# Kernel tuning notes

Measured on AMD Instinct MI355X. Metric: run time of the kernel, lower is better.

## Reference

```python
import jax, jax.numpy as jnp
from jax import lax
import numpy as np

D_MODEL = 2048
BATCH = 4
SEQ = 4096
DEPTH = 4

GRID_W = 64
CTX_LEN = 256
MLA_HEADS = 8
MLA_Q_LORA = 512
MLA_KV_LORA = 256
MLA_NOPE = 128
MLA_ROPE = 64
MLA_V = 128
NA_HEADS = 16
NA_HEAD_DIM = 64
NA_WIN_ROWS = 8
NA_WIN_COLS = 16
LRU_WIDTH = 1024
LRU_BLOCKS = 16
LRU_BLOCK = LRU_WIDTH // LRU_BLOCKS
LRU_C = 8.0
CONV_WIDTH = 4
N_BRANCH = 3
BRANCH_W = 1024
ROPE_BASE = 10000.0
EPS = 1e-6
Q_BLOCK = 128
N_MIX = MLA_Q_LORA + MLA_KV_LORA + MLA_ROPE + 3 * NA_HEADS * NA_HEAD_DIM + LRU_WIDTH
N_GATE = N_BRANCH * BRANCH_W + N_BRANCH * D_MODEL
N_IN = N_MIX + N_GATE


def rms_norm(x, g):
    x32 = x.astype(jnp.float32)
    y = x32 * lax.rsqrt(jnp.mean(x32 * x32, axis=-1, keepdims=True) + EPS)
    return (y * g.astype(jnp.float32)).astype(x.dtype)


def rope_half(x, ang):
    n = x.shape[-1] // 2
    x1, x2 = x[..., :n], x[..., n:]
    cos = jnp.cos(ang).astype(x.dtype)
    sin = jnp.sin(ang).astype(x.dtype)
    return jnp.concatenate([x1 * cos - x2 * sin, x1 * sin + x2 * cos], axis=-1)


def axial_rope_angles(n_tokens, dim):
    t = jnp.arange(n_tokens)
    row = (t // GRID_W).astype(jnp.float32)
    col = (t % GRID_W).astype(jnp.float32)
    half = dim // 2
    inv = 1.0 / (ROPE_BASE ** (jnp.arange(0, half, 2, dtype=jnp.float32) / half))
    return row[:, None] * inv, col[:, None] * inv


def axial_rope(x, ang_row, ang_col):
    half = x.shape[-1] // 2
    return jnp.concatenate([rope_half(x[..., :half], ang_row), rope_half(x[..., half:], ang_col)], axis=-1)


def mla_branch(p_q, p_kv, p_kr, n_ctx, q_norm_g, kv_norm_g, w_uq, w_ukv, need_ctx):
    B, T, _ = p_q.shape
    S = T - n_ctx
    q = (rms_norm(p_q, q_norm_g) @ w_uq).reshape(B, T, MLA_HEADS, MLA_NOPE + MLA_ROPE)
    kv = (rms_norm(p_kv, kv_norm_g) @ w_ukv).reshape(B, T, MLA_HEADS, MLA_NOPE + MLA_V)
    q_nope, q_rope = q[..., :MLA_NOPE], q[..., MLA_NOPE:]
    k_nope, v = kv[..., :MLA_NOPE], kv[..., MLA_NOPE:]
    ang_r, ang_c = axial_rope_angles(S, MLA_ROPE)
    k_rope = jnp.concatenate([p_kr[:, :n_ctx], axial_rope(p_kr[:, n_ctx:], ang_r, ang_c)], axis=1)
    q_rope_lat = axial_rope(q_rope[:, n_ctx:], ang_r[:, None], ang_c[:, None])
    scale = (MLA_NOPE + MLA_ROPE) ** -0.5

    def attend(qn, qr, kn, kr, vv):
        s = jnp.einsum('bqhd,bkhd->bhqk', qn, kn) + jnp.einsum('bqhr,bkr->bhqk', qr, kr)
        p = jax.nn.softmax(s.astype(jnp.float32) * scale, axis=-1).astype(vv.dtype)
        return jnp.einsum('bhqk,bkhv->bqhv', p, vv)

    n_blk = S // Q_BLOCK
    qn_blk = q_nope[:, n_ctx:].reshape(B, n_blk, Q_BLOCK, MLA_HEADS, MLA_NOPE).transpose(1, 0, 2, 3, 4)
    qr_blk = q_rope_lat.reshape(B, n_blk, Q_BLOCK, MLA_HEADS, MLA_ROPE).transpose(1, 0, 2, 3, 4)
    o = lax.map(lambda qb: attend(qb[0], qb[1], k_nope, k_rope, v), (qn_blk, qr_blk))
    o_lat = o.transpose(1, 0, 2, 3, 4).reshape(B, S, MLA_HEADS * MLA_V)
    o_ctx = None
    if need_ctx:
        o_ctx = attend(q_nope[:, :n_ctx], q_rope[:, :n_ctx], k_nope[:, :n_ctx],
                       k_rope[:, :n_ctx], v[:, :n_ctx]).reshape(B, n_ctx, MLA_HEADS * MLA_V)
    return o_lat, o_ctx


def na_branch(p_q, p_k, p_v, n_ctx, rel_bias, need_ctx):
    B, T, _ = p_q.shape
    S = T - n_ctx
    rows = S // GRID_W
    kr = min(NA_WIN_ROWS, rows)
    kc = NA_WIN_COLS
    H, d = NA_HEADS, NA_HEAD_DIM
    q = p_q.reshape(B, T, H, d)
    k = p_k.reshape(B, T, H, d)
    v = p_v.reshape(B, T, H, d)
    q_ctx, k_ctx, v_ctx = q[:, :n_ctx], k[:, :n_ctx], v[:, :n_ctx]
    q_grid = q[:, n_ctx:].reshape(B, rows, GRID_W, H, d)
    k_grid = k[:, n_ctx:].reshape(B, rows, GRID_W, H, d)
    v_grid = v[:, n_ctx:].reshape(B, rows, GRID_W, H, d)
    cols = np.arange(GRID_W)
    col_start = np.clip(cols - kc // 2, 0, GRID_W - kc)
    col_idx = col_start[:, None] + np.arange(kc)[None, :]
    dc_idx = col_idx - cols[:, None] + (NA_WIN_COLS - 1)
    bias_c = rel_bias[:, :, dc_idx]
    scale = d ** -0.5

    def row_step(i):
        r0 = jnp.clip(i - kr // 2, 0, rows - kr)
        q_row = lax.dynamic_index_in_dim(q_grid, i, axis=1, keepdims=False)
        k_rows = lax.dynamic_slice_in_dim(k_grid, r0, kr, axis=1)
        v_rows = lax.dynamic_slice_in_dim(v_grid, r0, kr, axis=1)
        k_win = k_rows[:, :, col_idx]
        v_win = v_rows[:, :, col_idx]
        dr_idx = r0 + jnp.arange(kr) - i + (NA_WIN_ROWS - 1)
        bias = jnp.take(bias_c, dr_idx, axis=1).transpose(0, 2, 1, 3)
        s_loc = (jnp.einsum('bjhd,brjchd->bhjrc', q_row, k_win).astype(jnp.float32) * scale
                 + bias.astype(jnp.float32)[None])
        s_loc = s_loc.reshape(B, H, GRID_W, kr * kc)
        s_ctx = jnp.einsum('bjhd,bkhd->bhjk', q_row, k_ctx).astype(jnp.float32) * scale
        p = jax.nn.softmax(jnp.concatenate([s_loc, s_ctx], axis=-1), axis=-1).astype(v.dtype)
        p_loc = p[..., :kr * kc].reshape(B, H, GRID_W, kr, kc)
        p_ctx = p[..., kr * kc:]
        return (jnp.einsum('bhjrc,brjchd->bjhd', p_loc, v_win)
                + jnp.einsum('bhjk,bkhd->bjhd', p_ctx, v_ctx))

    o = lax.map(row_step, jnp.arange(rows))
    o_lat = o.transpose(1, 0, 2, 3, 4).reshape(B, S, H * d)
    o_ctx = None
    if need_ctx:
        s = jnp.einsum('bqhd,bkhd->bhqk', q_ctx, k_ctx).astype(jnp.float32) * scale
        p = jax.nn.softmax(s, axis=-1).astype(v.dtype)
        o_ctx = jnp.einsum('bhqk,bkhd->bqhd', p, v_ctx).reshape(B, n_ctx, H * d)
    return o_lat, o_ctx


def depthwise_conv_centred(x, w, b):
    L = x.shape[1]
    left = CONV_WIDTH // 2
    right = CONV_WIDTH - 1 - left
    xp = jnp.pad(x, ((0, 0), (left, right), (0, 0)))
    y = b
    for tap in range(CONV_WIDTH):
        y = y + xp[:, tap:tap + L] * w[tap]
    return y


def linear_combine(e1, e2):
    a1, b1 = e1
    a2, b2 = e2
    return a1 * a2, a2 * b1 + b2


def rglru_scan(x, w_gate, b_gate, lam, h0, reverse):
    B, L, W = x.shape
    x32 = x.astype(jnp.float32)
    xb = x32.reshape(B, L, LRU_BLOCKS, LRU_BLOCK)
    g = (jnp.einsum('blnk,nkj->blnj', xb, w_gate.astype(jnp.float32))
         + b_gate.astype(jnp.float32).reshape(LRU_BLOCKS, 2 * LRU_BLOCK))
    r = jax.nn.sigmoid(g[..., :LRU_BLOCK]).reshape(B, L, W)
    i_g = jax.nn.sigmoid(g[..., LRU_BLOCK:]).reshape(B, L, W)
    log_a = -LRU_C * r * jax.nn.softplus(-lam.astype(jnp.float32))
    a = jnp.exp(log_a)
    u = jnp.sqrt(jnp.maximum(-jnp.expm1(2.0 * log_a), 0.0)) * (i_g * x32)
    edge = -1 if reverse else 0
    u = u.at[:, edge].add(a[:, edge] * h0)
    _, h = lax.associative_scan(linear_combine, (a, u), reverse=reverse, axis=1)
    return h


def rglru_branch(p_x, n_ctx, conv_w, conv_b, w_gate, b_gate, lam, need_ctx):
    B = p_x.shape[0]
    xc = depthwise_conv_centred(p_x[:, :n_ctx], conv_w, conv_b)
    xl = depthwise_conv_centred(p_x[:, n_ctx:], conv_w, conv_b)
    zero = jnp.zeros((B, LRU_WIDTH), jnp.float32)
    hc_f = rglru_scan(xc, w_gate[0], b_gate[0], lam[0], zero, False)
    hc_b = rglru_scan(xc, w_gate[1], b_gate[1], lam[1], zero, True)
    hl_f = rglru_scan(xl, w_gate[0], b_gate[0], lam[0], hc_f[:, -1], False)
    hl_b = rglru_scan(xl, w_gate[1], b_gate[1], lam[1], hc_b[:, 0], True)
    o_lat = (hl_f + hl_b).astype(p_x.dtype)
    o_ctx = (hc_f + hc_b).astype(p_x.dtype) if need_ctx else None
    return o_lat, o_ctx


def merge_branches(o_a, o_b, o_c, pg, w_branch, w_out):
    B, L, _ = o_a.shape
    o = jnp.stack([o_a, o_b, o_c], axis=2)
    gp = pg[..., :N_BRANCH * BRANCH_W].reshape(B, L, N_BRANCH, BRANCH_W)
    mg = pg[..., N_BRANCH * BRANCH_W:].reshape(B, L, N_BRANCH, D_MODEL)
    y = jnp.einsum('blnw,nwd->blnd', o * jax.nn.silu(gp), w_branch)
    return jnp.sum(jax.nn.sigmoid(mg) * y, axis=2) @ w_out


def hybrid_mixer(h_lat, h_ctx, w_in, q_norm_g, kv_norm_g, w_uq, w_ukv, rel_bias,
                 conv_w, conv_b, lru_w_gate, lru_b_gate, lru_lambda, w_branch, w_out, need_ctx):
    n_ctx = h_ctx.shape[1]
    h_all = jnp.concatenate([h_ctx, h_lat], axis=1)
    p = h_all @ w_in[:, :N_MIX]
    na_w = NA_HEADS * NA_HEAD_DIM
    o0 = MLA_Q_LORA
    o1 = o0 + MLA_KV_LORA
    o2 = o1 + MLA_ROPE
    o3 = o2 + na_w
    o4 = o3 + na_w
    o5 = o4 + na_w
    p_q, p_kv, p_kr, na_q, na_k, na_v, p_x = jnp.split(p, [o0, o1, o2, o3, o4, o5], axis=-1)
    a_lat, a_ctx = mla_branch(p_q, p_kv, p_kr, n_ctx, q_norm_g, kv_norm_g, w_uq, w_ukv, need_ctx)
    b_lat, b_ctx = na_branch(na_q, na_k, na_v, n_ctx, rel_bias, need_ctx)
    c_lat, c_ctx = rglru_branch(p_x, n_ctx, conv_w, conv_b, lru_w_gate, lru_b_gate, lru_lambda, need_ctx)
    w_g = w_in[:, N_MIX:]
    y_lat = merge_branches(a_lat, b_lat, c_lat, h_lat @ w_g, w_branch, w_out)
    y_ctx = None
    if need_ctx:
        y_ctx = merge_branches(a_ctx, b_ctx, c_ctx, h_ctx @ w_g, w_branch, w_out)
    return y_lat, y_ctx


def setup_inputs(seed: int = 0) -> dict:
    key = jax.random.key(seed)
    ks = jax.random.split(key, 24)
    f32 = jnp.float32

    def nrm(k, shape, scale):
        return jax.random.normal(k, shape, f32) * scale

    u = jax.random.uniform(ks[15], (DEPTH, 2, LRU_WIDTH), f32, minval=0.9, maxval=0.999)
    a0 = u ** (1.0 / LRU_C)
    lru_lambda = jnp.log(a0) - jnp.log1p(-a0)
    return {
        "x": nrm(ks[0], (BATCH, SEQ, D_MODEL), 1.0),
        "c": nrm(ks[1], (BATCH, D_MODEL), 1.0),
        "ctx": nrm(ks[2], (BATCH, CTX_LEN, D_MODEL), 1.0),
        "c_ctx": nrm(ks[3], (D_MODEL,), 1.0),
        "ada_w": nrm(ks[4], (DEPTH, D_MODEL, 3 * D_MODEL), 0.01),
        "ada_b": nrm(ks[5], (DEPTH, 3 * D_MODEL), 0.02),
        "norm_g": 1.0 + nrm(ks[6], (DEPTH, D_MODEL), 0.02),
# ... rest of the reference not shown
```

## Files before the change

### kernel.hip

```cpp
#include <hip/hip_runtime.h>
#include <hip/hip_cooperative_groups.h>
#include <cstdio>
#include <cstdint>
namespace cg = cooperative_groups;

typedef unsigned short bf16_t;
typedef short bf16x8 __attribute__((ext_vector_type(8)));
typedef float f32x4 __attribute__((ext_vector_type(4)));
typedef float f32x16 __attribute__((ext_vector_type(16)));
typedef unsigned u32x4 __attribute__((ext_vector_type(4)));
typedef unsigned u32x2 __attribute__((ext_vector_type(2)));
#define LAS __attribute__((address_space(3)))

constexpr int DM = 2048, NB = 4, SEQ = 4096, NCTXT = 256, DEPTH = 4;
constexpr int NLAT = NB * SEQ, NCTX = NB * NCTXT, MROWS = NLAT + NCTX;
constexpr int NMIX = 4928, NMIXP = 5120, NGP = 3072, NMG = 6144, NINP = NMIXP + NGP + NMG, NIN = 14144;
constexpr int O_KR = 768, O_NAQ = 832, O_NAK = 1856, O_NAV = 2880, O_PX = 3904;
constexpr float EPS = 1e-6f, LOG2E = 1.4426950408889634f;
constexpr float C_MLA = 0.07216878364870322f * LOG2E;
constexpr float C_NA = 0.125f * LOG2E;
constexpr int NCHUNK = 68;

constexpr size_t al256(size_t x) { return (x + 255) / 256 * 256; }
constexpr size_t WS_WIN = 0;
// ... 414 lines not shown
    qkt(pA0, pA1, K_lds, KR_lds, qr, r32, hi); partialSM(pA0, pA1, m_reg, mnA, alA);
    SLOAD(1);
    asm volatile("s_waitcnt vmcnt(0)" ::: "memory"); SWRITE(1); __syncthreads();
    for (int j = 1; j + 1 < NT; j += 2) {
        SBAR(); qkt(pB0, pB1, K_lds + SHM_K, KR_lds + SHM_KR, qr, r32, hi);
        finishSM(pA0, pA1, alA, l_reg, pa0, pa1, pa2, pa3); SBAR();
        SLOAD(j + 1); SBAR();
        pv_d0(o, vb0, pa0, pa1, pa2, pa3); partialSM(pB0, pB1, m_reg, mnB, alB);
        __syncthreads(); asm volatile("s_waitcnt vmcnt(0)" ::: "memory"); SWRITE(0);
        RESC(alB); __syncthreads();
        SBAR(); qkt(pA0, pA1, K_lds, KR_lds, qr, r32, hi);
        finishSM(pB0, pB1, alB, l_reg, pa0, pa1, pa2, pa3); SBAR();
        SLOAD(j + 2); SBAR();
        pv_d0(o, vb0 + SHM_V, pa0, pa1, pa2, pa3); partialSM(pA0, pA1, m_reg, mnA, alA);
        __syncthreads(); asm volatile("s_waitcnt vmcnt(0)" ::: "memory"); SWRITE(1);
        RESC(alA); __syncthreads();
    }
    SBAR(); qkt(pB0, pB1, K_lds + SHM_K, KR_lds + SHM_KR, qr, r32, hi);
    finishSM(pA0, pA1, alA, l_reg, pa0, pa1, pa2, pa3); SBAR();
    pv_d0(o, vb0, pa0, pa1, pa2, pa3); partialSM(pB0, pB1, m_reg, mnB, alB);
    __syncthreads(); RESC(alB);
    finishSM(pB0, pB1, alB, l_reg, pa0, pa1, pa2, pa3); SBAR();
    pv_d0(o, vb0 + SHM_V, pa0, pa1, pa2, pa3);
    if (hi == 0) li_l[r32] = l_reg; asm volatile("s_waitcnt lgkmcnt(0)" ::: "memory");
    const int orow0 = qrow0 + wid * 32;
#pragma unroll
    for (int r = 0; r < 16; ++r) { const int orow = orow0 + crow(r, hi); const float rl = __builtin_amdgcn_rcpf(li_l[crow(r, hi)]);
#pragma unroll
        for (int d0 = 0; d0 < 4; ++d0) { const size_t idx = (size_t)orow * 3072 + h * 128 + d0 * 32 + r32;
            const float v = o[d0][r] * rl * bf1(GP[idx]); O[idx] = (bf16_t)(cvt_pk(v, 0.f) & 0xffffu); } }
    __syncthreads();
#undef TROW
#undef SLOAD
#undef SWRITE
#undef RESC
}
}

__device__ __forceinline__ void na_item(const bf16_t* __restrict__ PMIX, const bf16_t* __restrict__ GP, bf16_t* __restrict__ O, const float* __restrict__ bias, int item, int lane, LAS unsigned char* wl) {
    const int q = lane & 31, hi = lane >> 5;
    const bool lat = item < 8192;
    int b, h, gi = 0, jh = 0, qrow;
    if (lat) { b = item >> 11; h = (item >> 7) & 15; gi = (item >> 1) & 63; jh = item & 1; qrow = b * 4096 + gi * 64 + jh * 32 + q; }
    else { const int it = item - 8192; b = it >> 7; h = (it >> 3) & 15; qrow = NLAT + b * 256 + (it & 7) * 32 + q; }
    const int j = jh * 32 + q;
    const int c0 = min(max(j - 8, 0), 48), r0 = min(max(gi - 4, 0), 56);
    const bf16_t* qp = PMIX + (size_t)qrow * NMIXP + O_NAQ + h * 64 + hi * 8;
    bf16x8 qf[4];
#pragma unroll
    for (int ks = 0; ks < 4; ++ks) qf[ks] = *reinterpret_cast<const bf16x8*>(qp + ks * 16);
    f32x16 oT0 = {}, oT1 = {}; float m = -1e30f, l = 0.f;
    const int ntiles = lat ? 24 : 8;
    const float* bh = bias + h * (15 * 31);
    bf16x8 kf[4]; u32x4 vv[4];
#define NA_TROW(t_) ((lat && (t_) < 16) ? (b * 4096 + (r0 + ((t_) >> 1)) * 64 + ((t_) & 1) * 32) : (NLAT + b * 256 + (lat ? (t_) - 16 : (t_)) * 32))
#define NA_LOAD(KF, VV, t_) do { const int kr0_ = NA_TROW(t_); const bf16_t* kp_ = PMIX + (size_t)(kr0_ + q) * NMIXP + O_NAK + h * 64 + hi * 8; \
        _Pragma("unroll") for (int ks = 0; ks < 4; ++ks) KF[ks] = *reinterpret_cast<const bf16x8*>(kp_ + ks * 16); \
        const bf16_t* vp_ = PMIX + (size_t)(kr0_ + (lane >> 1)) * NMIXP + O_NAV + h * 64 + (lane & 1) * 32; \
        _Pragma("unroll") for (int c = 0; c < 4; ++c) VV[c] = *reinterpret_cast<const u32x4*>(vp_ + c * 8); } while (0)
    NA_LOAD(kf, vv, 0);
    for (int t = 0; t < ntiles; ++t) {
        int kr = 0, kblk = 0; const bool local = lat && t < 16;
        if (local) { kr = t >> 1; kblk = t & 1; }
        bf16x8 kfn[4]; u32x4 vvn[4];
        { const int tn = (t + 1 < ntiles) ? t + 1 : t; NA_LOAD(kfn, vvn, tn); }
        f32x16 p = {};
#pragma unroll
        for (int ks = 0; ks < 4; ++ks) p = __builtin_amdgcn_mfma_f32_32x32x16_bf16(kf[ks], qf[ks], p, 0, 0, 0);
#pragma unroll
        for (int c = 0; c < 4; ++c) *(LAS u32x4*)(wl + (lane >> 1) * 144 + (lane & 1) * 64 + c * 16) = vv[c];
        if (local) {
            const float* brow = bh + (r0 + kr - gi + 7) * 31 + 15 - j;
#pragma unroll
            for (int r = 0; r < 16; ++r) { const int kc = kblk * 32 + crow(r, hi); const bool valid = (kc >= c0) && (kc < c0 + 16);
                const float bv = valid ? brow[kc] : 0.f; p[r] = valid ? fmaf(bv, LOG2E, p[r]) : -INFINITY; }
        }
        float tmax = p[0];
#pragma unroll
        for (int r = 1; r < 16; ++r) tmax = fmaxf(tmax, p[r]);
        tmax = fmaxf(tmax, shx(tmax, lane, 32));
        const float mn = fmaxf(m, tmax), alpha = __builtin_amdgcn_exp2f(m - mn); m = mn;
        float ps = 0.f;
#pragma unroll
        for (int r = 0; r < 16; ++r) { p[r] = __builtin_amdgcn_exp2f(p[r] - mn); ps += p[r]; }
        l = l * alpha + ps;
#pragma unroll
        for (int r = 0; r < 16; ++r) { oT0[r] *= alpha; oT1[r] *= alpha; }
        asm volatile("s_waitcnt lgkmcnt(0)" ::: "memory"); __builtin_amdgcn_wave_barrier();
#pragma unroll
        for (int ks = 0; ks < 2; ++ks) {
            u32x4 pw; pw.x = cvt_pk(p[8 * ks + 0], p[8 * ks + 1]); pw.y = cvt_pk(p[8 * ks + 2], p[8 * ks + 3]); pw.z = cvt_pk(p[8 * ks + 4], p[8 * ks + 5]); pw.w = cvt_pk(p[8 * ks + 6], p[8 * ks + 7]);
            const bf16x8 pf = *reinterpret_cast<bf16x8*>(&pw);
#pragma unroll
            for (int db = 0; db < 2; ++db) {
                bf16x8 vf;
#pragma unroll
                for (int jj = 0; jj < 8; ++jj) { const int key = 16 * ks + 8 * (jj >> 2) + 4 * hi + (jj & 3); vf[jj] = *(const LAS short*)(wl + key * 144 + (32 * db + q) * 2); }
                if (db == 0) oT0 = __builtin_amdgcn_mfma_f32_32x32x16_bf16(vf, pf, oT0, 0, 0, 0);
                else oT1 = __builtin_amdgcn_mfma_f32_32x32x16_bf16(vf, pf, oT1, 0, 0, 0);
            }
        }
        asm volatile("s_waitcnt lgkmcnt(0)" ::: "memory"); __builtin_amdgcn_wave_barrier();
#pragma unroll
        for (int i4 = 0; i4 < 4; ++i4) { kf[i4] = kfn[i4]; vv[i4] = vvn[i4]; }
    }
#undef NA_TROW
#undef NA_LOAD
    const float inv = __builtin_amdgcn_rcpf(l + shx(l, lane, 32));
    const size_t ob = (size_t)qrow * 3072 + 1024 + h * 64;
#pragma unroll
    for (int db = 0; db < 2; ++db)
#pragma unroll
        for (int g = 0; g < 4; ++g) {
            const int d = 32 * db + 8 * g + 4 * hi;
            const u32x2 gw = *reinterpret_cast<const u32x2*>(GP + ob + d);
            float v0, v1, v2, v3;
            if (db == 0) { v0 = oT0[4 * g]; v1 = oT0[4 * g + 1]; v2 = oT0[4 * g + 2]; v3 = oT0[4 * g + 3]; } else { v0 = oT1[4 * g]; v1 = oT1[4 * g + 1]; v2 = oT1[4 * g + 2]; v3 = oT1[4 * g + 3]; }
            u32x2 w; w.x = cvt_pk(v0 * inv * bflo(gw.x), v1 * inv * bfhi(gw.x)); w.y = cvt_pk(v2 * inv * bflo(gw.y), v3 * inv * bfhi(gw.y));
            *reinterpret_cast<u32x2*>(O + ob + d) = w;
        }
}

__device__ __forceinline__ void lru_gate_item(const bf16_t* __restrict__ PMIX, const bf16_t* __restrict__ WG, const float* __restrict__ convw, const float* __restrict__ convb,
                                              const float* __restrict__ bg, const float* __restrict__ lam, float* __restrict__ LA, float* __restrict__ LU, int item, LAS unsigned char* lds) {
    const int tid = opaque_v(threadIdx.x), lane = tid & 63, wid = tid >> 6;
    const int tt = item >> 4, blk = item & 15, row0 = tt * 64;
    const int seg0 = row0 < NLAT ? (row0 & ~4095) : (NLAT + ((row0 - NLAT) & ~255)), seg1 = seg0 + (row0 < NLAT ? 4096 : 256);
    LAS float* xcf = (LAS float*)lds;
    LAS unsigned char* xcb = lds + 64 * 68 * 4;
    {
        const int tl = tid >> 3, cg8 = (tid & 7) * 8, row = row0 + tl, ch = blk * 64 + cg8;
        float xc[8];
        { const f32x4 b0 = *(const f32x4*)(convb + ch), b1 = *(const f32x4*)(convb + ch + 4); xc[0] = b0[0]; xc[1] = b0[1]; xc[2] = b0[2]; xc[3] = b0[3]; xc[4] = b1[0]; xc[5] = b1[1]; xc[6] = b1[2]; xc[7] = b1[3]; }
#pragma unroll
        for (int tap = 0; tap < 4; ++tap) {
            const int rr = row + tap - 2;
            if (rr >= seg0 && rr < seg1) {
                const u32x4 pv = *(const u32x4*)(PMIX + (size_t)rr * NMIXP + O_PX + ch);
                const f32x4 w0 = *(const f32x4*)(convw + tap * 1024 + ch), w1 = *(const f32x4*)(convw + tap * 1024 + ch + 4);
                xc[0] += w0[0] * bflo(pv.x); xc[1] += w0[1] * bfhi(pv.x); xc[2] += w0[2] * bflo(pv.y); xc[3] += w0[3] * bfhi(pv.y);
                xc[4] += w1[0] * bflo(pv.z); xc[5] += w1[1] * bfhi(pv.z); xc[6] += w1[2] * bflo(pv.w); xc[7] += w1[3] * bfhi(pv.w);
            }
        }
        *(LAS f32x4*)(xcf + tl * 68 + cg8) = (f32x4){xc[0], xc[1], xc[2], xc[3]}; *(LAS f32x4*)(xcf + tl * 68 + cg8 + 4) = (f32x4){xc[4], xc[5], xc[6], xc[7]};
        u32x4 w; w.x = cvt_pk(xc[0], xc[1]); w.y = cvt_pk(xc[2], xc[3]); w.z = cvt_pk(xc[4], xc[5]); w.w = cvt_pk(xc[6], xc[7]);
        *(LAS u32x4*)(xcb + tl * 144 + cg8 * 2) = w;
    }
    __syncthreads();
    {
        const int dir = wid >> 2, th = (wid >> 1) & 1, chh = wid & 1, q = lane & 31, hi = lane >> 5;
        const int cl = 32 * chh + q, ch = blk * 64 + cl;
        const bf16_t* wt = WG + (size_t)(dir * 16 + blk) * 128 * 64;
        f32x16 accR = {}, accI = {};
#pragma unroll
        for (int ks = 0; ks < 4; ++ks) {
            const bf16x8 af = *(const LAS bf16x8*)(xcb + (32 * th + q) * 144 + (16 * ks + 8 * hi) * 2);
            const bf16x8 br = *reinterpret_cast<const bf16x8*>(wt + (size_t)cl * 64 + 16 * ks + 8 * hi);
            const bf16x8 bi = *reinterpret_cast<const bf16x8*>(wt + (size_t)(64 + cl) * 64 + 16 * ks + 8 * hi);
            accR = __builtin_amdgcn_mfma_f32_32x32x16_bf16(af, br, accR, 0, 0, 0);
            accI = __builtin_amdgcn_mfma_f32_32x32x16_bf16(af, bi, accI, 0, 0, 0);
        }
        const float brv = bg[dir * 2048 + blk * 128 + cl], biv = bg[dir * 2048 + blk * 128 + 64 + cl];
        float sp; { const float xs = __expf(-lam[dir * 1024 + ch]);
            sp = xs < 0.05f ? xs * (1.f - xs * (0.5f - xs * ((1.f / 3.f) - xs * (0.25f - xs * 0.2f)))) : __logf(1.f + xs); }
#pragma unroll
        for (int r = 0; r < 16; ++r) {
            const int tl = 32 * th + crow(r, hi);
            const float rg = sigmoidf_(accR[r] + brv), ig = sigmoidf_(accI[r] + biv);
            const float log_a = -8.f * rg * sp, a = __expf(log_a), ym = -2.f * log_a;
            const float om = ym < 0.1f ? ym * (1.f - ym * (0.5f - ym * ((1.f / 6.f) - ym * ((1.f / 24.f) - ym * (1.f / 120.f))))) : 1.f - __expf(-ym);
            const float u = __builtin_sqrtf(fmaxf(om, 0.f)) * (ig * xcf[tl * 68 + cl]);
            const size_t idx = ((size_t)dir * MROWS + row0 + tl) * 1024 + ch;
            LA[idx] = a; LU[idx] = u;
        }
    }
    __syncthreads();
}
__device__ __forceinline__ int chunk_row0(int b, int c) { return c < 4 ? NLAT + b * 256 + c * 64 : b * 4096 + (c - 4) * 64; }
__device__ __forceinline__ void lru_pass1_item(const float* __restrict__ LA, const float* __restrict__ LU, float* __restrict__ AGG, int item) {
    const int g = item * 512 + opaque_v(threadIdx.x), ch = (g & 255) * 4, dir = (g >> 8) & 1, bc = g >> 9, c = bc % NCHUNK, b = bc / NCHUNK;
    const int row0 = chunk_row0(b, c);
    const float* ap = LA + ((size_t)dir * MROWS + row0) * 1024 + ch; const float* up = LU + ((size_t)dir * MROWS + row0) * 1024 + ch;
    f32x4 A = {1.f, 1.f, 1.f, 1.f}, H = {0.f, 0.f, 0.f, 0.f};
#pragma unroll 8
    for (int t = 0; t < 64; ++t) { const int tt = dir ? 63 - t : t; const f32x4 a = *(const f32x4*)(ap + (size_t)tt * 1024), u = *(const f32x4*)(up + (size_t)tt * 1024); A *= a; H = a * H + u; }
    float* o = AGG + (((size_t)(dir * NB + b) * NCHUNK + c) * 1024 + ch) * 2;
    *(f32x4*)o = (f32x4){A[0], H[0], A[1], H[1]}; *(f32x4*)(o + 4) = (f32x4){A[2], H[2], A[3], H[3]};
}
__device__ __forceinline__ void lru_pass3_item(const float* __restrict__ LA, const float* __restrict__ LU, const float* __restrict__ AGG, const bf16_t* __restrict__ GP, bf16_t* __restrict__ O, int item, LAS unsigned char* lds) {
    const int tid = opaque_v(threadIdx.x);
    const int cg = item & 7, bc = item >> 3, c = bc % NCHUNK, b = bc / NCHUNK, row0 = chunk_row0(b, c), ch0 = cg * 128;
    LAS float* S = (LAS float*)lds;
#pragma unroll 4
    for (int p = 0; p < 16; ++p) { const int e = p * 512 + tid, arr = e >> 11, rem = e & 2047, tok = rem >> 5, c4 = rem & 31;
        const float* src = ((arr & 1) ? LU : LA) + ((size_t)(arr >> 1) * MROWS + row0 + tok) * 1024 + ch0 + c4 * 4;
        *(LAS f32x4*)(S + (arr * 64 + tok) * 128 + c4 * 4) = *(const f32x4*)src; }
    __syncthreads();
    if (tid < 256) {
        const int dir = tid >> 7, ch = tid & 127;
        float h = 0.f;
        const float* ag = AGG + ((size_t)(dir * NB + b) * NCHUNK * 1024 + ch0 + ch) * 2;
#define AGG_STEP(cc) do { const f32x2_t q_ = *(const f32x2_t*)(ag + (size_t)(cc) * 2048); h = q_[0] * h + q_[1]; } while (0)
        if (dir == 0) {
#pragma unroll 4
            for (int cc = 0; cc < c; ++cc) AGG_STEP(cc);
        } else if (c < 4) { for (int cc = 3; cc > c; --cc) AGG_STEP(cc); }
        else { for (int cc = 3; cc >= 0; --cc) AGG_STEP(cc);
#pragma unroll 4
               for (int cc = NCHUNK - 1; cc > c; --cc) AGG_STEP(cc); }
#undef AGG_STEP
        LAS float* sa = S + (dir * 2) * 64 * 128 + ch; LAS float* su = sa + 64 * 128;
#pragma unroll 8
        for (int t = 0; t < 64; ++t) { const int tt = dir ? 63 - t : t; h = sa[tt * 128] * h + su[tt * 128]; su[tt * 128] = h; }
    }
    __syncthreads();
#pragma unroll
    for (int p = 0; p < 4; ++p) { const int e = p * 512 + tid, tok = e >> 5, c4 = e & 31;
        const f32x4 hf = *(const LAS f32x4*)(S + (1 * 64 + tok) * 128 + c4 * 4), hb = *(const LAS f32x4*)(S + (3 * 64 + tok) * 128 + c4 * 4);
        const size_t oi = (size_t)(row0 + tok) * 3072 + 2048 + ch0 + c4 * 4; const u32x2 gw = *(const u32x2*)(GP + oi);
        u32x2 w; w.x = cvt_pk((hf[0] + hb[0]) * bflo(gw.x), (hf[1] + hb[1]) * bfhi(gw.x)); w.y = cvt_pk((hf[2] + hb[2]) * bflo(gw.y), (hf[3] + hb[3]) * bfhi(gw.y));
        *(u32x2*)(O + oi) = w; }
    __syncthreads();
}

__device__ __forceinline__ void transpose_item(const float* __restrict__ W, int ld_src, int k0, int n0src, const float* __restrict__ kscale, bf16_t* __restrict__ WT, int ldt, int n0dst, LAS float* scr, int lane) {
#pragma unroll 8
    for (int i = 0; i < 32; ++i) { const int kk = 2 * i + (lane >> 5); float v = W[(size_t)(k0 + kk) * ld_src + n0src + (lane & 31)]; if (kscale) v *= kscale[k0 + kk]; scr[kk * 33 + (lane & 31)] = v; }
    asm volatile("s_waitcnt lgkmcnt(0)" ::: "memory"); __builtin_amdgcn_wave_barrier();
    const int c = lane & 7;
#pragma unroll
    for (int jn = 0; jn < 4; ++jn) { const int n = (lane >> 3) + 8 * jn; const LAS float* s = scr + (8 * c) * 33 + n;
        u32x4 o; o.x = cvt_pk(s[0 * 33], s[1 * 33]); o.y = cvt_pk(s[2 * 33], s[3 * 33]); o.z = cvt_pk(s[4 * 33], s[5 * 33]); o.w = cvt_pk(s[6 * 33], s[7 * 33]);
        *(u32x4*)(WT + (size_t)(n0dst + n) * ldt + k0 + 8 * c) = o; }
    asm volatile("s_waitcnt lgkmcnt(0)" ::: "memory"); __builtin_amdgcn_wave_barrier();
}


#define XB_TMO      128
#define XB_XCNT(j)  (256  + 64 * (j))
#define XB_XSUB(j)  (1280 + 64 * (j))
#define XB_XGEN(j)  (2304 + 64 * (j))
#define XB_TOP      3328
#define XB_TOPGEN   3392
#define XCD_BAR_WORDS 3456
#define XB_SPIN_CAP (1u << 22)
__device__ __forceinline__ unsigned xb_ld(unsigned* p)              { return __hip_atomic_load(p, __ATOMIC_RELAXED, __HIP_MEMORY_SCOPE_AGENT); }
__device__ __forceinline__ unsigned xb_add(unsigned* p, unsigned v) { return __hip_atomic_fetch_add(p, v, __ATOMIC_RELAXED, __HIP_MEMORY_SCOPE_AGENT); }
__device__ __forceinline__ unsigned xb_xcc_id() { return (unsigned)__builtin_amdgcn_s_getreg((3 << 11) | 20) & 0xFu; }
#define XB_SPIN(cond, bar) do { unsigned _sp = 0; while (cond) { __builtin_amdgcn_s_sleep(1); \
    if ((++_sp & 255u) == 0u) { if (xb_ld(&(bar)[XB_TMO])) break; if (_sp > XB_SPIN_CAP) { atomicAdd(&(bar)[XB_TMO], 1u); break; } } } } while (0)
struct XcdBarrier { unsigned* bar; unsigned x; volatile LAS unsigned* st; };
__device__ __forceinline__ XcdBarrier xcd_barrier_post(unsigned* bar, volatile LAS unsigned* st) {
    XcdBarrier b; b.bar = bar; b.x = xb_xcc_id(); b.st = st;
    if (threadIdx.x == 0) (void)xb_add(&bar[XB_XCNT(b.x)], 1u);
    return b;
}
__device__ __forceinline__ void xcd_barrier_complete(unsigned* bar, unsigned x, unsigned& nloc, unsigned& nx) {
    const unsigned G = gridDim.x * gridDim.y * gridDim.z;
    unsigned sum, cnt, mine, sp = 0u;
    for (;;) {
        sum = 0u; cnt = 0u; mine = 0u;
#pragma unroll
        for (unsigned j = 0; j < 16; ++j) { const unsigned c = xb_ld(&bar[XB_XCNT(j)]); sum += c; cnt += (c > 0u) ? 1u : 0u; mine = (j == x) ? c : mine; }
// ... 138 lines not shown
    }
    GRID_SYNC();

    for (int layer = 0; layer < DEPTH; ++layer) {
        const bool need_ctx = layer < DEPTH - 1;
        { PHASE_IDS
        for (int row = gw; row < MROWS; row += NGW) {
            const bool lat = row < NLAT;
            const float* src = (layer == 0) ? (lat ? x_in + (size_t)row * DM : ctx_in + (size_t)(row - NLAT) * DM) : XCUR + (size_t)row * DM;
            const float* mr = MOD + (size_t)layer * 5 * 6144 + (size_t)(lat ? (row >> 12) : 4) * 6144;
            f32x4 v[8]; float ss = 0.f;
#pragma unroll
            for (int jv = 0; jv < 8; ++jv) { v[jv] = *(const f32x4*)(src + 4 * (lane + 64 * jv)); ss += (v[jv][0] * v[jv][0] + v[jv][1] * v[jv][1]) + (v[jv][2] * v[jv][2] + v[jv][3] * v[jv][3]); }
            const float rinv = rsqrtf(wave_sum(ss, lane) * (1.f / DM) + EPS);
#pragma unroll
            for (int jv = 0; jv < 8; ++jv) { const int col = 4 * (lane + 64 * jv);
                const f32x4 gg = *(const f32x4*)(norm_g + layer * DM + col), sh = *(const f32x4*)(mr + col), sc = *(const f32x4*)(mr + 2048 + col);
                const f32x4 hh = (v[jv] * rinv * gg) * (sc + 1.f) + sh;
                u32x2 w; w.x = cvt_pk(hh[0], hh[1]); w.y = cvt_pk(hh[2], hh[3]); *(u32x2*)(HB + (size_t)row * DM + col) = w; }
        } }
        XSYNC();
        {
            PHASE_IDS
            pg8::Gemm g{HB, WIN + (size_t)layer * NINP * DM, DM, DM, DM, 0, 0}; pg8::Sched S; S.init(MROWS, NINP, G, bid, 1);
            EpiIn E{PMIX, GP, MG, RSQ};
            pg8::gemm_phase<EpiIn>(lds, g, S, E);
        }
        XSYNC();
        {
            PHASE_IDS
            { pg8::Gemm g{PMIX, WUQ + (size_t)layer * 1536 * 512, NMIXP, 512, 512, 0, 0}; pg8::Sched S; S.init(MROWS, 1536, G, bid, 1);
              EpiQ E{QB, RSQ, ROPE}; pg8::gemm_phase<EpiQ>(lds, g, S, E); }
            { pg8::Gemm g{PMIX + 512, WUKV + (size_t)layer * 2048 * 256, NMIXP, 256, 256, 0, 0}; pg8::Sched S; S.init(MROWS, 2048, G, bid, 1);
              EpiKV E{KVB, RSQ}; pg8::gemm_phase<EpiKV>(lds, g, S, E); }
            for (int i = bid * 512 + tid; i < MROWS * 4; i += G * 512) {
                const int row = i >> 2, hf = (i >> 1) & 1, sub = i & 1;
                const bf16_t* src = PMIX + (size_t)row * NMIXP + O_KR + 32 * hf + 8 * sub;
                u32x4 a = *(const u32x4*)src, b2 = *(const u32x4*)(src + 16);
                if (row < NLAT) {
                    const int s = row & 4095, pos = hf ? (s & 63) : (s >> 6);
                    const float* cp = ROPE + (pos * 16 + 8 * sub) * 2;
                    float x1[8] = {bflo(a.x), bfhi(a.x), bflo(a.y), bfhi(a.y), bflo(a.z), bfhi(a.z), bflo(a.w), bfhi(a.w)};
                    float x2[8] = {bflo(b2.x), bfhi(b2.x), bflo(b2.y), bfhi(b2.y), bflo(b2.z), bfhi(b2.z), bflo(b2.w), bfhi(b2.w)};
                    float o1[8], o2[8];
#pragma unroll
                    for (int e = 0; e < 8; ++e) { const float cv = cp[2 * e], sv = cp[2 * e + 1]; o1[e] = x1[e] * cv - x2[e] * sv; o2[e] = x1[e] * sv + x2[e] * cv; }
                    a.x = cvt_pk(o1[0], o1[1]); a.y = cvt_pk(o1[2], o1[3]); a.z = cvt_pk(o1[4], o1[5]); a.w = cvt_pk(o1[6], o1[7]);
                    b2.x = cvt_pk(o2[0], o2[1]); b2.y = cvt_pk(o2[2], o2[3]); b2.z = cvt_pk(o2[4], o2[5]); b2.w = cvt_pk(o2[6], o2[7]);
                }
                bf16_t* dst = KRB + (size_t)row * 64 + 32 * hf + 8 * sub;
                *(u32x4*)dst = a; *(u32x4*)(dst + 16) = b2;
            }
            __syncthreads();
            for (int it = bid; it < (MROWS / 64) * 16; it += G)
                lru_gate_item(PMIX, WG + (size_t)layer * 32 * 128 * 64, conv_w + (size_t)layer * 4 * 1024, conv_b + (size_t)layer * 1024, b_gate + (size_t)layer * 2 * 2048, lam_in + (size_t)layer * 2 * 1024, LA, LU, it, lds);
        }
        XSYNC();
        {
            PHASE_IDS
            const int nmla = 512 + (need_ctx ? 32 : 0);
            for (int u = bid; u < nmla; u += G) {
                if (u < 512) { const int b = u >> 7, h = (u >> 4) & 7, qb = u & 15;
                    mla::attn_unit(QB, KVB, KRB, GP, OB, b * 4096 + qb * 256, h, b * 4096, NLAT + b * 256, 64, 68, (char*)lds_raw); }
                else { const int b = (u - 512) >> 3, h = (u - 512) & 7;
                    mla::attn_unit(QB, KVB, KRB, GP, OB, NLAT + b * 256, h, 0, NLAT + b * 256, 0, 4, (char*)lds_raw); }
            }
            __syncthreads();
            const int nna = 8192 + (need_ctx ? 512 : 0);
            for (int it = gw; it < nna; it += NGW) na_item(PMIX, GP, OB, rel_bias + (size_t)layer * 16 * 15 * 31, it, lane, lds + wid * 4608);
            for (int it = bid; it < (NB * NCHUNK * 2 * 256) / 512; it += G) lru_pass1_item(LA, LU, AGG, it);
        }
        XSYNC();
        { PHASE_IDS
        for (int it = bid; it < NB * NCHUNK * 8; it += G) lru_pass3_item(LA, LU, AGG, GP, OB, it, lds); }
        XSYNC();
        {
            PHASE_IDS
            const int Mrows = need_ctx ? MROWS : NLAT;
            pg8::Gemm g{OB, WBR + (size_t)layer * 3 * 2048 * 1024, 3072, 1024, 1024, 1024, (size_t)2048 * 1024}; pg8::Sched S; S.init(Mrows, DM, G, bid, 3);
            EpiMerge E{MG, MTMP, HB}; pg8::gemm_phase<EpiMerge>(lds, g, S, E);
        }
        XSYNC();
        {
            PHASE_IDS
            const int Mrows = need_ctx ? MROWS : NLAT;
            pg8::Gemm g{HB, WOUT + (size_t)layer * DM * DM, DM, DM, DM, 0, 0}; pg8::Sched S; S.init(Mrows, DM, G, bid, 1);
            EpiOut E{x_in, ctx_in, XCUR, MOD + (size_t)layer * 5 * 6144, layer}; pg8::gemm_phase<EpiOut>(lds, g, S, E);
        }
        XSYNC();
    }
    { PHASE_IDS
    for (int row = gw; row < NLAT; row += NGW) {
        const float* src = XCUR + (size_t)row * DM;
        f32x4 v[8]; float ss = 0.f;
#pragma unroll
        for (int jv = 0; jv < 8; ++jv) { v[jv] = *(const f32x4*)(src + 4 * (lane + 64 * jv)); ss += (v[jv][0] * v[jv][0] + v[jv][1] * v[jv][1]) + (v[jv][2] * v[jv][2] + v[jv][3] * v[jv][3]); }
        const float rinv = rsqrtf(wave_sum(ss, lane) * (1.f / DM) + EPS);
#pragma unroll
        for (int jv = 0; jv < 8; ++jv) { const int col = 4 * (lane + 64 * jv); *(f32x4*)(args.out + (size_t)row * DM + col) = v[jv] * rinv * *(const f32x4*)(fng + col); }
    } }
}

extern "C" void kernel_launch(void* const* d_in, const int* in_sizes, int n_in, void* d_out, int out_size, void* d_ws, size_t ws_size, hipStream_t stream) {
    static int grid = 0;
    if (grid == 0) {
        if (n_in != 21 || ws_size < WS_END) { fprintf(stderr, "kernel_launch: n_in %d ws %zu (need %zu): nothing launched\n", n_in, ws_size, (size_t)WS_END); grid = -1; return; }
        int dev = 0, cus = 0, per_cu = 0;
        if (hipGetDevice(&dev) != hipSuccess || hipDeviceGetAttribute(&cus, hipDeviceAttributeMultiprocessorCount, dev) != hipSuccess) { grid = -1; return; }
// ... 15 lines not shown
```

Baseline: 10.85 ms.

## Deepen NA K/V prefetch, cache LRU gate weights, parallelise LRU carry-in scan

Neighbourhood attention now keeps three K/V tiles in flight in rotating register sets instead of one prefetched tile, to hide global-load latency. The LRU gate phase becomes a persistent loop that reloads conv weights, gate weight fragments, biases and the softplus only when the channel block changes, instead of on every item. The LRU pass-2 item issues all its global loads before the LDS stores, and splits the serial carry-in scan over chunk aggregates across two thread halves that are combined through LDS. The deeper prefetch raises register pressure and could lower occupancy.

```diff
diff --git a/kernel.hip b/kernel.hip
--- a/kernel.hip
+++ b/kernel.hip
@@ -490,58 +490,51 @@
     f32x16 oT0 = {}, oT1 = {}; float m = -1e30f, l = 0.f;
     const int ntiles = lat ? 24 : 8;
     const float* bh = bias + h * (15 * 31);
-    bf16x8 kf[4]; u32x4 vv[4];
 #define NA_TROW(t_) ((lat && (t_) < 16) ? (b * 4096 + (r0 + ((t_) >> 1)) * 64 + ((t_) & 1) * 32) : (NLAT + b * 256 + (lat ? (t_) - 16 : (t_)) * 32))
 #define NA_LOAD(KF, VV, t_) do { const int kr0_ = NA_TROW(t_); const bf16_t* kp_ = PMIX + (size_t)(kr0_ + q) * NMIXP + O_NAK + h * 64 + hi * 8; \
         _Pragma("unroll") for (int ks = 0; ks < 4; ++ks) KF[ks] = *reinterpret_cast<const bf16x8*>(kp_ + ks * 16); \
         const bf16_t* vp_ = PMIX + (size_t)(kr0_ + (lane >> 1)) * NMIXP + O_NAV + h * 64 + (lane & 1) * 32; \
         _Pragma("unroll") for (int c = 0; c < 4; ++c) VV[c] = *reinterpret_cast<const u32x4*>(vp_ + c * 8); } while (0)
-    NA_LOAD(kf, vv, 0);
-    for (int t = 0; t < ntiles; ++t) {
-        int kr = 0, kblk = 0; const bool local = lat && t < 16;
-        if (local) { kr = t >> 1; kblk = t & 1; }
-        bf16x8 kfn[4]; u32x4 vvn[4];
-        { const int tn = (t + 1 < ntiles) ? t + 1 : t; NA_LOAD(kfn, vvn, tn); }
-        f32x16 p = {};
-#pragma unroll
-        for (int ks = 0; ks < 4; ++ks) p = __builtin_amdgcn_mfma_f32_32x32x16_bf16(kf[ks], qf[ks], p, 0, 0, 0);
-#pragma unroll
-        for (int c = 0; c < 4; ++c) *(LAS u32x4*)(wl + (lane >> 1) * 144 + (lane & 1) * 64 + c * 16) = vv[c];
-        if (local) {
-            const float* brow = bh + (r0 + kr - gi + 7) * 31 + 15 - j;
-#pragma unroll
-            for (int r = 0; r < 16; ++r) { const int kc = kblk * 32 + crow(r, hi); const bool valid = (kc >= c0) && (kc < c0 + 16);
-                const float bv = valid ? brow[kc] : 0.f; p[r] = valid ? fmaf(bv, LOG2E, p[r]) : -INFINITY; }
-        }
-        float tmax = p[0];
-#pragma unroll
-        for (int r = 1; r < 16; ++r) tmax = fmaxf(tmax, p[r]);
-        tmax = fmaxf(tmax, shx(tmax, lane, 32));
-        const float mn = fmaxf(m, tmax), alpha = __builtin_amdgcn_exp2f(m - mn); m = mn;
-        float ps = 0.f;
-#pragma unroll
-        for (int r = 0; r < 16; ++r) { p[r] = __builtin_amdgcn_exp2f(p[r] - mn); ps += p[r]; }
-        l = l * alpha + ps;
-#pragma unroll
-        for (int r = 0; r < 16; ++r) { oT0[r] *= alpha; oT1[r] *= alpha; }
-        asm volatile("s_waitcnt lgkmcnt(0)" ::: "memory"); __builtin_amdgcn_wave_barrier();
-#pragma unroll
-        for (int ks = 0; ks < 2; ++ks) {
-            u32x4 pw; pw.x = cvt_pk(p[8 * ks + 0], p[8 * ks + 1]); pw.y = cvt_pk(p[8 * ks + 2], p[8 * ks + 3]); pw.z = cvt_pk(p[8 * ks + 4], p[8 * ks + 5]); pw.w = cvt_pk(p[8 * ks + 6], p[8 * ks + 7]);
-            const bf16x8 pf = *reinterpret_cast<bf16x8*>(&pw);
-#pragma unroll
-            for (int db = 0; db < 2; ++db) {
-                bf16x8 vf;
-#pragma unroll
-                for (int jj = 0; jj < 8; ++jj) { const int key = 16 * ks + 8 * (jj >> 2) + 4 * hi + (jj & 3); vf[jj] = *(const LAS short*)(wl + key * 144 + (32 * db + q) * 2); }
-                if (db == 0) oT0 = __builtin_amdgcn_mfma_f32_32x32x16_bf16(vf, pf, oT0, 0, 0, 0);
-                else oT1 = __builtin_amdgcn_mfma_f32_32x32x16_bf16(vf, pf, oT1, 0, 0, 0);
-            }
-        }
-        asm volatile("s_waitcnt lgkmcnt(0)" ::: "memory"); __builtin_amdgcn_wave_barrier();
-#pragma unroll
-        for (int i4 = 0; i4 < 4; ++i4) { kf[i4] = kfn[i4]; vv[i4] = vvn[i4]; }
-    }
+#define NA_TILE(KF, VV, t) do { \
+        const bool local = lat && (t) < 16; const int kr = (t) >> 1, kblk = (t) & 1; \
+        f32x16 p = {}; \
+        _Pragma("unroll") for (int ks = 0; ks < 4; ++ks) p = __builtin_amdgcn_mfma_f32_32x32x16_bf16(KF[ks], qf[ks], p, 0, 0, 0); \
+        _Pragma("unroll") for (int c = 0; c < 4; ++c) *(LAS u32x4*)(wl + (lane >> 1) * 144 + (lane & 1) * 64 + c * 16) = VV[c]; \
+        if ((t) + 3 < ntiles) NA_LOAD(KF, VV, (t) + 3); \
+        if (local) { \
+            const float* brow = bh + (r0 + kr - gi + 7) * 31 + 15 - j; \
+            _Pragma("unroll") for (int r = 0; r < 16; ++r) { const int kc = kblk * 32 + crow(r, hi); const bool valid = (kc >= c0) && (kc < c0 + 16); \
+                const float bv = valid ? brow[kc] : 0.f; p[r] = valid ? fmaf(bv, LOG2E, p[r]) : -INFINITY; } \
+        } \
+        float tmax = p[0]; \
+        _Pragma("unroll") for (int r = 1; r < 16; ++r) tmax = fmaxf(tmax, p[r]); \
+        tmax = fmaxf(tmax, shx(tmax, lane, 32)); \
+        const float mn = fmaxf(m, tmax), alpha = __builtin_amdgcn_exp2f(m - mn); m = mn; \
+        float ps = 0.f; \
+        _Pragma("unroll") for (int r = 0; r < 16; ++r) { p[r] = __builtin_amdgcn_exp2f(p[r] - mn); ps += p[r]; } \
+        l = l * alpha + ps; \
+        _Pragma("unroll") for (int r = 0; r < 16; ++r) { oT0[r] *= alpha; oT1[r] *= alpha; } \
+        asm volatile("s_waitcnt lgkmcnt(0)" ::: "memory"); __builtin_amdgcn_wave_barrier(); \
+        _Pragma("unroll") for (int ks = 0; ks < 2; ++ks) { \
+            u32x4 pw; pw.x = cvt_pk(p[8 * ks + 0], p[8 * ks + 1]); pw.y = cvt_pk(p[8 * ks + 2], p[8 * ks + 3]); pw.z = cvt_pk(p[8 * ks + 4], p[8 * ks + 5]); pw.w = cvt_pk(p[8 * ks + 6], p[8 * ks + 7]); \
+            const bf16x8 pf = *reinterpret_cast<bf16x8*>(&pw); \
+            _Pragma("unroll") for (int db = 0; db < 2; ++db) { \
+                bf16x8 vf; \
+                _Pragma("unroll") for (int jj = 0; jj < 8; ++jj) { const int key = 16 * ks + 8 * (jj >> 2) + 4 * hi + (jj & 3); vf[jj] = *(const LAS short*)(wl + key * 144 + (32 * db + q) * 2); } \
+                if (db == 0) oT0 = __builtin_amdgcn_mfma_f32_32x32x16_bf16(vf, pf, oT0, 0, 0, 0); \
+                else oT1 = __builtin_amdgcn_mfma_f32_32x32x16_bf16(vf, pf, oT1, 0, 0, 0); \
+            } \
+        } \
+        asm volatile("s_waitcnt lgkmcnt(0)" ::: "memory"); __builtin_amdgcn_wave_barrier(); \
+    } while (0)
+    bf16x8 kfa[4], kfb[4], kfc[4]; u32x4 vva[4], vvb[4], vvc[4];
+    NA_LOAD(kfa, vva, 0); NA_LOAD(kfb, vvb, 1); NA_LOAD(kfc, vvc, 2);
+    for (int t0 = 0; t0 < ntiles; t0 += 3) {
+        NA_TILE(kfa, vva, t0);
+        if (t0 + 1 < ntiles) NA_TILE(kfb, vvb, t0 + 1);
+        if (t0 + 2 < ntiles) NA_TILE(kfc, vvc, t0 + 2);
+    }
+#undef NA_TILE
 #undef NA_TROW
 #undef NA_LOAD
     const float inv = __builtin_amdgcn_rcpf(l + shx(l, lane, 32));
@@ -559,60 +552,69 @@
         }
 }
 
-__device__ __forceinline__ void lru_gate_item(const bf16_t* __restrict__ PMIX, const bf16_t* __restrict__ WG, const float* __restrict__ convw, const float* __restrict__ convb,
-                                              const float* __restrict__ bg, const float* __restrict__ lam, float* __restrict__ LA, float* __restrict__ LU, int item, LAS unsigned char* lds) {
+__device__ __forceinline__ void lru_gate_phase(const bf16_t* __restrict__ PMIX, const bf16_t* __restrict__ WG, const float* __restrict__ convw, const float* __restrict__ convb,
+                                               const float* __restrict__ bg, const float* __restrict__ lam, float* __restrict__ LA, float* __restrict__ LU, int bid, int G, LAS unsigned char* lds) {
     const int tid = opaque_v(threadIdx.x), lane = tid & 63, wid = tid >> 6;
-    const int tt = item >> 4, blk = item & 15, row0 = tt * 64;
-    const int seg0 = row0 < NLAT ? (row0 & ~4095) : (NLAT + ((row0 - NLAT) & ~255)), seg1 = seg0 + (row0 < NLAT ? 4096 : 256);
     LAS float* xcf = (LAS float*)lds;
     LAS unsigned char* xcb = lds + 64 * 68 * 4;
-    {
-        const int tl = tid >> 3, cg8 = (tid & 7) * 8, row = row0 + tl, ch = blk * 64 + cg8;
-        float xc[8];
-        { const f32x4 b0 = *(const f32x4*)(convb + ch), b1 = *(const f32x4*)(convb + ch + 4); xc[0] = b0[0]; xc[1] = b0[1]; xc[2] = b0[2]; xc[3] = b0[3]; xc[4] = b1[0]; xc[5] = b1[1]; xc[6] = b1[2]; xc[7] = b1[3]; }
-#pragma unroll
-        for (int tap = 0; tap < 4; ++tap) {
-            const int rr = row + tap - 2;
-            if (rr >= seg0 && rr < seg1) {
-                const u32x4 pv = *(const u32x4*)(PMIX + (size_t)rr * NMIXP + O_PX + ch);
-                const f32x4 w0 = *(const f32x4*)(convw + tap * 1024 + ch), w1 = *(const f32x4*)(convw + tap * 1024 + ch + 4);
-                xc[0] += w0[0] * bflo(pv.x); xc[1] += w0[1] * bfhi(pv.x); xc[2] += w0[2] * bflo(pv.y); xc[3] += w0[3] * bfhi(pv.y);
-                xc[4] += w1[0] * bflo(pv.z); xc[5] += w1[1] * bfhi(pv.z); xc[6] += w1[2] * bflo(pv.w); xc[7] += w1[3] * bfhi(pv.w);
+    const int tl_s = tid >> 3, cg8 = (tid & 7) * 8;
+    const int dir = wid >> 2, th = (wid >> 1) & 1, chh = wid & 1, q = lane & 31, hi = lane >> 5, cl = 32 * chh + q;
+    int cur_blk = -1;
+    f32x4 cw[4][2], cb0, cb1; bf16x8 br[4], bi[4]; float brv = 0.f, biv = 0.f, sp = 0.f;
+    for (int item = bid; item < (MROWS / 64) * 16; item += G) {
+        const int tt = item >> 4, blk = item & 15, row0 = tt * 64;
+        if (blk != cur_blk) {
+            cur_blk = blk;
+            const int chs = blk * 64 + cg8;
+            cb0 = *(const f32x4*)(convb + chs); cb1 = *(const f32x4*)(convb + chs + 4);
+#pragma unroll
+            for (int tap = 0; tap < 4; ++tap) { cw[tap][0] = *(const f32x4*)(convw + tap * 1024 + chs); cw[tap][1] = *(const f32x4*)(convw + tap * 1024 + chs + 4); }
+            const bf16_t* wt = WG + (size_t)(dir * 16 + blk) * 128 * 64;
+#pragma unroll
+            for (int ks = 0; ks < 4; ++ks) { br[ks] = *reinterpret_cast<const bf16x8*>(wt + (size_t)cl * 64 + 16 * ks + 8 * hi); bi[ks] = *reinterpret_cast<const bf16x8*>(wt + (size_t)(64 + cl) * 64 + 16 * ks + 8 * hi); }
+            brv = bg[dir * 2048 + blk * 128 + cl]; biv = bg[dir * 2048 + blk * 128 + 64 + cl];
+            const float xs = __expf(-lam[dir * 1024 + blk * 64 + cl]);
+            sp = xs < 0.05f ? xs * (1.f - xs * (0.5f - xs * ((1.f / 3.f) - xs * (0.25f - xs * 0.2f)))) : __logf(1.f + xs);
+        }
+        const int seg0 = row0 < NLAT ? (row0 & ~4095) : (NLAT + ((row0 - NLAT) & ~255)), seg1 = seg0 + (row0 < NLAT ? 4096 : 256);
+        {
+            const int row = row0 + tl_s, chs = blk * 64 + cg8;
+            f32x4 x0 = cb0, x1 = cb1;
+#pragma unroll
+            for (int tap = 0; tap < 4; ++tap) {
+                const int rr = row + tap - 2;
+                if (rr >= seg0 && rr < seg1) {
+                    const u32x4 pv = *(const u32x4*)(PMIX + (size_t)rr * NMIXP + O_PX + chs);
+                    x0 += cw[tap][0] * (f32x4){bflo(pv.x), bfhi(pv.x), bflo(pv.y), bfhi(pv.y)};
+                    x1 += cw[tap][1] * (f32x4){bflo(pv.z), bfhi(pv.z), bflo(pv.w), bfhi(pv.w)};
+                }
             }
-        }
-        *(LAS f32x4*)(xcf + tl * 68 + cg8) = (f32x4){xc[0], xc[1], xc[2], xc[3]}; *(LAS f32x4*)(xcf + tl * 68 + cg8 + 4) = (f32x4){xc[4], xc[5], xc[6], xc[7]};
-        u32x4 w; w.x = cvt_pk(xc[0], xc[1]); w.y = cvt_pk(xc[2], xc[3]); w.z = cvt_pk(xc[4], xc[5]); w.w = cvt_pk(xc[6], xc[7]);
-        *(LAS u32x4*)(xcb + tl * 144 + cg8 * 2) = w;
-    }
-    __syncthreads();
-    {
-        const int dir = wid >> 2, th = (wid >> 1) & 1, chh = wid & 1, q = lane & 31, hi = lane >> 5;
-        const int cl = 32 * chh + q, ch = blk * 64 + cl;
-        const bf16_t* wt = WG + (size_t)(dir * 16 + blk) * 128 * 64;
-        f32x16 accR = {}, accI = {};
-#pragma unroll
-        for (int ks = 0; ks < 4; ++ks) {
-            const bf16x8 af = *(const LAS bf16x8*)(xcb + (32 * th + q) * 144 + (16 * ks + 8 * hi) * 2);
-            const bf16x8 br = *reinterpret_cast<const bf16x8*>(wt + (size_t)cl * 64 + 16 * ks + 8 * hi);
-            const bf16x8 bi = *reinterpret_cast<const bf16x8*>(wt + (size_t)(64 + cl) * 64 + 16 * ks + 8 * hi);
-            accR = __builtin_amdgcn_mfma_f32_32x32x16_bf16(af, br, accR, 0, 0, 0);
-            accI = __builtin_amdgcn_mfma_f32_32x32x16_bf16(af, bi, accI, 0, 0, 0);
-        }
-        const float brv = bg[dir * 2048 + blk * 128 + cl], biv = bg[dir * 2048 + blk * 128 + 64 + cl];
-        float sp; { const float xs = __expf(-lam[dir * 1024 + ch]);
-            sp = xs < 0.05f ? xs * (1.f - xs * (0.5f - xs * ((1.f / 3.f) - xs * (0.25f - xs * 0.2f)))) : __logf(1.f + xs); }
-#pragma unroll
-        for (int r = 0; r < 16; ++r) {
-            const int tl = 32 * th + crow(r, hi);
-            const float rg = sigmoidf_(accR[r] + brv), ig = sigmoidf_(accI[r] + biv);
-            const float log_a = -8.f * rg * sp, a = __expf(log_a), ym = -2.f * log_a;
-            const float om = ym < 0.1f ? ym * (1.f - ym * (0.5f - ym * ((1.f / 6.f) - ym * ((1.f / 24.f) - ym * (1.f / 120.f))))) : 1.f - __expf(-ym);
-            const float u = __builtin_sqrtf(fmaxf(om, 0.f)) * (ig * xcf[tl * 68 + cl]);
-            const size_t idx = ((size_t)dir * MROWS + row0 + tl) * 1024 + ch;
-            LA[idx] = a; LU[idx] = u;
-        }
-    }
-    __syncthreads();
+            *(LAS f32x4*)(xcf + tl_s * 68 + cg8) = x0; *(LAS f32x4*)(xcf + tl_s * 68 + cg8 + 4) = x1;
+            *(LAS u32x4*)(xcb + tl_s * 144 + cg8 * 2) = pack8(x0, x1);
+        }
+        __syncthreads();
+        {
+            const int ch = blk * 64 + cl;
+            f32x16 accR = {}, accI = {};
+#pragma unroll
+            for (int ks = 0; ks < 4; ++ks) {
+                const bf16x8 af = *(const LAS bf16x8*)(xcb + (32 * th + q) * 144 + (16 * ks + 8 * hi) * 2);
+                accR = __builtin_amdgcn_mfma_f32_32x32x16_bf16(af, br[ks], accR, 0, 0, 0);
+                accI = __builtin_amdgcn_mfma_f32_32x32x16_bf16(af, bi[ks], accI, 0, 0, 0);
+            }
+#pragma unroll
+            for (int r = 0; r < 16; ++r) {
+                const int tl = 32 * th + crow(r, hi);
+                const float rg = sigmoidf_(accR[r] + brv), ig = sigmoidf_(accI[r] + biv);
+                const float log_a = -8.f * rg * sp, av = __expf(log_a), ym = -2.f * log_a;
+                const float om = ym < 0.1f ? ym * (1.f - ym * (0.5f - ym * ((1.f / 6.f) - ym * ((1.f / 24.f) - ym * (1.f / 120.f))))) : 1.f - __expf(-ym);
+                const float u = __builtin_sqrtf(fmaxf(om, 0.f)) * (ig * xcf[tl * 68 + cl]);
+                const size_t idx = ((size_t)dir * MROWS + row0 + tl) * 1024 + ch;
+                LA[idx] = av; LU[idx] = u;
+            }
+        }
+        __syncthreads();
+    }
 }
 __device__ __forceinline__ int chunk_row0(int b, int c) { return c < 4 ? NLAT + b * 256 + c * 64 : b * 4096 + (c - 4) * 64; }
 __device__ __forceinline__ void lru_pass1_item(const float* __restrict__ LA, const float* __restrict__ LU, float* __restrict__ AGG, int item) {
@@ -629,24 +631,30 @@
     const int tid = opaque_v(threadIdx.x);
     const int cg = item & 7, bc = item >> 3, c = bc % NCHUNK, b = bc / NCHUNK, row0 = chunk_row0(b, c), ch0 = cg * 128;
     LAS float* S = (LAS float*)lds;
-#pragma unroll 4
-    for (int p = 0; p < 16; ++p) { const int e = p * 512 + tid, arr = e >> 11, rem = e & 2047, tok = rem >> 5, c4 = rem & 31;
-        const float* src = ((arr & 1) ? LU : LA) + ((size_t)(arr >> 1) * MROWS + row0 + tok) * 1024 + ch0 + c4 * 4;
-        *(LAS f32x4*)(S + (arr * 64 + tok) * 128 + c4 * 4) = *(const f32x4*)src; }
+    LAS float* CX = (LAS float*)(lds + 131072);
+    {
+        f32x4 tv[16];
+#pragma unroll
+        for (int p = 0; p < 16; ++p) { const int e = p * 512 + tid, arr = e >> 11, rem = e & 2047, tok = rem >> 5, c4 = rem & 31;
+            tv[p] = *(const f32x4*)(((arr & 1) ? LU : LA) + ((size_t)(arr >> 1) * MROWS + row0 + tok) * 1024 + ch0 + c4 * 4); }
+#pragma unroll
+        for (int p = 0; p < 16; ++p) { const int e = p * 512 + tid, arr = e >> 11, rem = e & 2047, tok = rem >> 5, c4 = rem & 31;
+            *(LAS f32x4*)(S + (arr * 64 + tok) * 128 + c4 * 4) = tv[p]; }
+    }
+    const int dir = (tid >> 7) & 1, ch = tid & 127, half = tid >> 8;
+    float cA = 1.f, cH = 0.f;
+    {
+        const float* ag = AGG + ((size_t)(dir * NB + b) * NCHUNK * 1024 + ch0 + ch) * 2;
+        const int n = dir == 0 ? c : (c < 4 ? 3 - c : 4 + (NCHUNK - 1 - c));
+        const int k0 = half ? (n >> 1) : 0, k1 = half ? n : (n >> 1);
+#pragma unroll 8
+        for (int k = k0; k < k1; ++k) { const int cc = dir == 0 ? k : ((c < 4 || k < 4) ? 3 - k : NCHUNK - 1 - (k - 4));
+            const f32x2_t q_ = *(const f32x2_t*)(ag + (size_t)cc * 2048); cA *= q_[0]; cH = q_[0] * cH + q_[1]; }
+    }
+    if (half) { CX[(tid - 256) * 2] = cA; CX[(tid - 256) * 2 + 1] = cH; }
     __syncthreads();
     if (tid < 256) {
-        const int dir = tid >> 7, ch = tid & 127;
-        float h = 0.f;
-        const float* ag = AGG + ((size_t)(dir * NB + b) * NCHUNK * 1024 + ch0 + ch) * 2;
-#define AGG_STEP(cc) do { const f32x2_t q_ = *(const f32x2_t*)(ag + (size_t)(cc) * 2048); h = q_[0] * h + q_[1]; } while (0)
-        if (dir == 0) {
-#pragma unroll 4
-            for (int cc = 0; cc < c; ++cc) AGG_STEP(cc);
-        } else if (c < 4) { for (int cc = 3; cc > c; --cc) AGG_STEP(cc); }
-        else { for (int cc = 3; cc >= 0; --cc) AGG_STEP(cc);
-#pragma unroll 4
-               for (int cc = NCHUNK - 1; cc > c; --cc) AGG_STEP(cc); }
-#undef AGG_STEP
+        float h = CX[tid * 2] * cH + CX[tid * 2 + 1];
         LAS float* sa = S + (dir * 2) * 64 * 128 + ch; LAS float* su = sa + 64 * 128;
 #pragma unroll 8
         for (int t = 0; t < 64; ++t) { const int tt = dir ? 63 - t : t; h = sa[tt * 128] * h + su[tt * 128]; su[tt * 128] = h; }
@@ -891,8 +899,7 @@
                 *(u32x4*)dst = a; *(u32x4*)(dst + 16) = b2;
             }
             __syncthreads();
-            for (int it = bid; it < (MROWS / 64) * 16; it += G)
-                lru_gate_item(PMIX, WG + (size_t)layer * 32 * 128 * 64, conv_w + (size_t)layer * 4 * 1024, conv_b + (size_t)layer * 1024, b_gate + (size_t)layer * 2 * 2048, lam_in + (size_t)layer * 2 * 1024, LA, LU, it, lds);
+            lru_gate_phase(PMIX, WG + (size_t)layer * 32 * 128 * 64, conv_w + (size_t)layer * 4 * 1024, conv_b + (size_t)layer * 1024, b_gate + (size_t)layer * 2 * 2048, lam_in + (size_t)layer * 2 * 1024, LA, LU, bid, G, lds);
         }
         XSYNC();
         {
```

Measured after the change: 10.51 ms. 1.03x faster.
